# Performance work log

Hardware: AMD Instinct MI355X
Metric: run time of the kernel (lower is better)

The kernel has to match this reference:

```python
"""Hybrid bidirectional encoder block: parallel gated merge of a short gated convolution
mixer and a bidirectional gated DeltaNet linear-attention mixer, with adaLN conditioning.

Inputs:
  x            (BATCH, SEQ, D_MODEL)      residual stream
  c            (BATCH, D_MODEL)           per-sequence conditioning vector
  per-layer parameters stacked on a leading DEPTH axis
Output:
  y            (BATCH, SEQ, D_MODEL)      final-RMSNormed residual stream
"""
import jax, jax.numpy as jnp
from jax import lax
import numpy as np

D_MODEL = 1024
BATCH = 2
SEQ = 8192
DEPTH = 1

D_CONV = D_MODEL
CONV_A_WIDTH = 3
GDN_HEADS = D_MODEL // 128
HEAD_K = 128
HEAD_V = 128
KEY_DIM = GDN_HEADS * HEAD_K
VAL_DIM = GDN_HEADS * HEAD_V
CONV_QKV_WIDTH = 5
N_DIR = 2
CHUNK = 64
NORM_EPS = 1e-6
L2_EPS = 1e-6
SPLITS = (D_CONV, D_CONV, D_CONV, D_CONV,
          KEY_DIM, KEY_DIM, VAL_DIM, VAL_DIM,
          N_DIR * GDN_HEADS, N_DIR * GDN_HEADS,
          D_MODEL, D_MODEL)
N_IN = sum(SPLITS)


def rmsnorm(x, w):
    xf = x.astype(jnp.float32)
    y = xf * lax.rsqrt(jnp.mean(xf * xf, axis=-1, keepdims=True) + NORM_EPS)
    return (y * w.astype(jnp.float32)).astype(x.dtype)


def l2norm(x):
    return x * lax.rsqrt(jnp.sum(x * x, axis=-1, keepdims=True) + L2_EPS)


def dwconv_centred(x, w):
    k = w.shape[0]
    return lax.conv_general_dilated(
        x, w[:, None, :].astype(x.dtype), window_strides=(1,),
        padding=[(k // 2, k // 2)], dimension_numbers=('NWC', 'WIO', 'NWC'),
        feature_group_count=x.shape[-1])


def gated_delta_chunked(q, k, v, g, beta):
    """Gated delta rule S_t = a_t S_{t-1}(I - b_t k_t k_t^T) + b_t v_t k_t^T, o_t = S_t q_t.
    q, k: (B, H, S, dk) l2-normalised; v: (B, H, S, dv); g: (B, H, S) log-decay; beta: (B, H, S).
    Returns (B, H, S, dv). All float32."""
    bsz, nh, slen, dk = q.shape
    dv = v.shape[-1]
    nc = slen // CHUNK
    q = q * (dk ** -0.5)
    q = q.reshape(bsz, nh, nc, CHUNK, dk)
    k = k.reshape(bsz, nh, nc, CHUNK, dk)
    v = v.reshape(bsz, nh, nc, CHUNK, dv)
    beta = beta.reshape(bsz, nh, nc, CHUNK)
    g = jnp.cumsum(g.reshape(bsz, nh, nc, CHUNK), axis=-1)
    idx = jnp.arange(CHUNK)
    incl = idx[:, None] >= idx[None, :]
    strict = idx[:, None] > idx[None, :]
    diff = g[..., :, None] - g[..., None, :]
    decay = jnp.where(incl, jnp.exp(jnp.where(incl, diff, 0.0)), 0.0)
    kk = jnp.einsum('bhnid,bhnjd->bhnij', k, k)
    lower = jnp.where(strict, beta[..., :, None] * kk * decay, 0.0)
    eye = jnp.eye(CHUNK, dtype=q.dtype)
    tmat = lax.linalg.triangular_solve(eye + lower, jnp.broadcast_to(eye, lower.shape),
                                       left_side=True, lower=True, unit_diagonal=True)
    eg = jnp.exp(g)
    u = jnp.einsum('bhnij,bhnjd->bhnid', tmat, v * beta[..., None])
    w = jnp.einsum('bhnij,bhnjd->bhnid', tmat, k * (beta * eg)[..., None])
    a_qk = jnp.einsum('bhnid,bhnjd->bhnij', q, k) * decay
    q_dec = q * eg[..., None]
    g_last = g[..., -1]
    k_dec = k * jnp.exp(g_last[..., None] - g)[..., None]
    gl = jnp.exp(g_last)
    xs = tuple(jnp.moveaxis(t, 2, 0) for t in (q_dec, k_dec, u, w, a_qk, gl))

    def step(state, inp):
        qd, kd, uu, ww, aqk, gll = inp
        v_new = uu - jnp.einsum('bhcd,bhde->bhce', ww, state)
        o = jnp.einsum('bhcd,bhde->bhce', qd, state) + jnp.einsum('bhij,bhje->bhie', aqk, v_new)
        state = state * gll[..., None, None] + jnp.einsum('bhcd,bhce->bhde', kd, v_new)
        return state, o

    state0 = jnp.zeros((bsz, nh, dk, dv), jnp.float32)
    _, o = lax.scan(step, state0, xs)
    return jnp.moveaxis(o, 0, 2).reshape(bsz, nh, slen, dv)


def setup_inputs(seed: int = 0) -> dict:
    key = jax.random.key(seed)
    ks = jax.random.split(key, 16)
    f32 = jnp.float32
    x = jax.random.normal(ks[0], (BATCH, SEQ, D_MODEL), f32)
    c = jax.random.normal(ks[1], (BATCH, D_MODEL), f32)
    w_ada = jax.random.normal(ks[2], (DEPTH, D_MODEL, 3 * D_MODEL), f32) * D_MODEL ** -0.5
    b_ada = jax.random.normal(ks[3], (DEPTH, 3 * D_MODEL), f32) * 0.02
    norm_w = 1.0 + 0.01 * jax.random.normal(ks[4], (DEPTH, D_MODEL), f32)
    w_in = jax.random.normal(ks[5], (DEPTH, D_MODEL, N_IN), f32) * D_MODEL ** -0.5
    conv_a_w = jax.random.normal(ks[6], (DEPTH, CONV_A_WIDTH, D_CONV), f32) * CONV_A_WIDTH ** -0.5
    conv_qkv_w = jax.random.normal(ks[7], (DEPTH, CONV_QKV_WIDTH, 2 * KEY_DIM + VAL_DIM), f32) * CONV_QKV_WIDTH ** -0.5
    a_log = jnp.log(jax.random.uniform(ks[8], (DEPTH, N_DIR, GDN_HEADS), f32, 1.0, 16.0))
    dt = jnp.exp(jax.random.uniform(ks[9], (DEPTH, N_DIR, GDN_HEADS), f32,
                                    float(np.log(1e-3)), float(np.log(1e-1))))
    dt_bias = dt + jnp.log(-jnp.expm1(-dt))
    gdn_norm_w = 1.0 + 0.01 * jax.random.normal(ks[10], (DEPTH, HEAD_V), f32)
    w_pa = jax.random.normal(ks[11], (DEPTH, D_CONV, D_MODEL), f32) * D_CONV ** -0.5
    w_pb = jax.random.normal(ks[12], (DEPTH, VAL_DIM, D_MODEL), f32) * VAL_DIM ** -0.5
    w_o = jax.random.normal(ks[13], (DEPTH, D_MODEL, D_MODEL), f32) * D_MODEL ** -0.5
    final_norm_w = 1.0 + 0.01 * jax.random.normal(ks[14], (D_MODEL,), f32)
    return {"x": x, "c": c, "w_ada": w_ada, "b_ada": b_ada, "norm_w": norm_w, "w_in": w_in,
            "conv_a_w": conv_a_w, "conv_qkv_w": conv_qkv_w, "a_log": a_log, "dt_bias": dt_bias,
            "gdn_norm_w": gdn_norm_w, "w_pa": w_pa, "w_pb": w_pb, "w_o": w_o,
            "final_norm_w": final_norm_w}


def reference(x, c, w_ada, b_ada, norm_w, w_in, conv_a_w, conv_qkv_w, a_log, dt_bias,
              gdn_norm_w, w_pa, w_pb, w_o, final_norm_w):
    bsz, slen, _ = x.shape
    dt_ = x.dtype
    split_pts = [int(p) for p in np.cumsum(SPLITS)[:-1]]
    for l in range(DEPTH):
        mod = jax.nn.silu(c) @ w_ada[l] + b_ada[l]
        shift, scale, gate = jnp.split(mod, 3, axis=-1)
        h = rmsnorm(x, norm_w[l]) * (1.0 + scale[:, None, :]) + shift[:, None, :]

        proj = h @ w_in[l]
        (a_bg, a_cg, a_x, a_z, q, k, v, z_b, a_raw, b_raw,
         gate_a_raw, gate_b_raw) = jnp.split(proj, split_pts, axis=-1)

        ya = a_cg * dwconv_centred(a_bg * a_x, conv_a_w[l])
        ya = ya * jax.nn.silu(a_z)
        ya = ya @ w_pa[l]

        qkv = jax.nn.silu(dwconv_centred(jnp.concatenate([q, k, v], axis=-1), conv_qkv_w[l]))
        q, k, v = jnp.split(qkv, [KEY_DIM, 2 * KEY_DIM], axis=-1)
        q = l2norm(q.astype(jnp.float32).reshape(bsz, slen, GDN_HEADS, HEAD_K))
        k = l2norm(k.astype(jnp.float32).reshape(bsz, slen, GDN_HEADS, HEAD_K))
        v = v.astype(jnp.float32).reshape(bsz, slen, GDN_HEADS, HEAD_V)
        a_raw = a_raw.astype(jnp.float32).reshape(bsz, slen, N_DIR, GDN_HEADS)
        b_raw = b_raw.astype(jnp.float32).reshape(bsz, slen, N_DIR, GDN_HEADS)
        g = -jnp.exp(a_log[l].astype(jnp.float32)) * jax.nn.softplus(a_raw + dt_bias[l].astype(jnp.float32))
        beta = jax.nn.sigmoid(b_raw)
        q2 = jnp.concatenate([q, jnp.flip(q, 1)], axis=2)
        k2 = jnp.concatenate([k, jnp.flip(k, 1)], axis=2)
        v2 = jnp.concatenate([v, jnp.flip(v, 1)], axis=2)
        g2 = jnp.concatenate([g[:, :, 0], jnp.flip(g[:, :, 1], 1)], axis=2)
        b2 = jnp.concatenate([beta[:, :, 0], jnp.flip(beta[:, :, 1], 1)], axis=2)
        o = gated_delta_chunked(jnp.swapaxes(q2, 1, 2), jnp.swapaxes(k2, 1, 2),
                                jnp.swapaxes(v2, 1, 2), jnp.swapaxes(g2, 1, 2),
                                jnp.swapaxes(b2, 1, 2))
        o = o[:, :GDN_HEADS] + jnp.flip(o[:, GDN_HEADS:], axis=2)
        o = jnp.swapaxes(o, 1, 2)
        o = o * lax.rsqrt(jnp.mean(o * o, axis=-1, keepdims=True) + NORM_EPS) * gdn_norm_w[l].astype(jnp.float32)
        z = z_b.astype(jnp.float32).reshape(bsz, slen, GDN_HEADS, HEAD_V)
        yb = (o * jax.nn.silu(z)).reshape(bsz, slen, VAL_DIM).astype(dt_)
        yb = yb @ w_pb[l]

        merged = jax.nn.sigmoid(gate_a_raw) * ya + jax.nn.sigmoid(gate_b_raw) * yb
        x = x + gate[:, None, :] * (merged @ w_o[l])
    return rmsnorm(x, final_norm_w)
```

## Files before the change

kernel.hip:

```cpp
#include <hip/hip_runtime.h>
#include <hip/hip_cooperative_groups.h>
#include <cstdio>
#include <cstdint>
namespace cg = cooperative_groups;

#define DI __device__ __forceinline__
#define PG8_LAS __attribute__((address_space(3)))
typedef unsigned short bf16_t;
typedef short bf16x8 __attribute__((ext_vector_type(8)));
typedef float f32x4 __attribute__((ext_vector_type(4)));
typedef float f32x2 __attribute__((ext_vector_type(2)));
typedef unsigned u32x4 __attribute__((ext_vector_type(4)));
typedef unsigned u32x2 __attribute__((ext_vector_type(2)));

namespace pg8 {
constexpr int BM = 256, BK = 64, HALF = 128, HTB = HALF * BK * 2, STAGE_BYTES = 8 * HTB, NXCD = 8, WGM = 8;
__host__ __device__ __forceinline__ int lds_byte(int r, int c) { const int st = (r >> 4) * 2 + (c >> 5), rr = r & 15, cc = c & 31, ob = rr * 64 + cc * 2; return st * 1024 + (ob ^ (((ob >> 9) & 1) << 5)); }
__host__ __device__ __forceinline__ void stage_rc(int b, int& R, int& C) { const int st = b / 1024, sb = b % 1024, swz = sb ^ (((sb >> 9) & 1) << 5); R = (st >> 1) * 16 + swz / 64; C = (st & 1) * 32 + (swz % 64) / 2; }
__host__ __device__ __forceinline__ int perm32(int rho) { const int n = rho >> 4, i = rho & 15; return 8 * (i >> 2) + 4 * n + (i & 3); }
struct Unit { int pm, pn; };
struct Gemm { const bf16_t* A; const bf16_t* Bt; int M, N, K; };
struct StaticOrder {
    int nM, nN, nwg, G, c;
    __host__ __device__ void init(int M, int N, int G_, int c_) { nM = M / BM; nN = N / BM; nwg = nM * nN; G = G_; c = c_; }
// ... 213 lines not shown
};
struct EpiB {
    static constexpr bool PERM = true, AFTER_DRAIN = false;
    bf16_t* QKV;
    DI void operator()(const f32x4 (&acc)[2][2][4][2], const pg8::Unit& u, int wr, int wc, int fr, int fq) const {
        const int row0 = u.pm * 256 + wr * 64 + fr, pn = u.pn;
        bf16_t* O = QKV + (size_t)(pn >> 2) * (UNIT / 2) + (size_t)(256 * (pn & 3) + 32 * wc + 8 * fq);
#pragma unroll
        for (int ai = 0; ai < 2; ++ai)
#pragma unroll
            for (int m = 0; m < 4; ++m)
#pragma unroll
                for (int bj = 0; bj < 2; ++bj) {
                    const f32x4 v0 = acc[ai][bj][m][0], v1 = acc[ai][bj][m][1];
                    u32x4 w; w.x = cvt_pk_bf16(v0[0], v0[1]); w.y = cvt_pk_bf16(v0[2], v0[3]); w.z = cvt_pk_bf16(v1[0], v1[1]); w.w = cvt_pk_bf16(v1[2], v1[3]);
                    store_wt16(O + (size_t)(row0 + ai * 128 + m * 16) * D + bj * 128, w);
                }
    }
};
struct EpiYa {
    static constexpr bool PERM = true, AFTER_DRAIN = false;
    bf16_t* SGA;
    DI void operator()(const f32x4 (&acc)[2][2][4][2], const pg8::Unit& u, int wr, int wc, int fr, int fq) const {
        const int row0 = u.pm * 256 + wr * 64 + fr; bf16_t* O = SGA + (size_t)(256 * u.pn + 32 * wc + 8 * fq);
#pragma unroll
        for (int ai = 0; ai < 2; ++ai)
#pragma unroll
            for (int m = 0; m < 4; ++m)
#pragma unroll
                for (int bj = 0; bj < 2; ++bj) {
                    u32x4* p = (u32x4*)(O + (size_t)(row0 + ai * 128 + m * 16) * D + bj * 128);
                    const u32x4 s = *p; const f32x4 v0 = acc[ai][bj][m][0], v1 = acc[ai][bj][m][1];
                    u32x4 w; w.x = cvt_pk_bf16(bf_lo(s.x) * v0[0], bf_hi(s.x) * v0[1]); w.y = cvt_pk_bf16(bf_lo(s.y) * v0[2], bf_hi(s.y) * v0[3]);
                    w.z = cvt_pk_bf16(bf_lo(s.z) * v1[0], bf_hi(s.z) * v1[1]); w.w = cvt_pk_bf16(bf_lo(s.w) * v1[2], bf_hi(s.w) * v1[3]);
                    *p = w;
                }
    }
};
struct EpiYb {
    static constexpr bool PERM = true, AFTER_DRAIN = false;
    bf16_t* MA; const bf16_t* SGB;
    DI void operator()(const f32x4 (&acc)[2][2][4][2], const pg8::Unit& u, int wr, int wc, int fr, int fq) const {
        const int row0 = u.pm * 256 + wr * 64 + fr; const size_t c0 = (size_t)(256 * u.pn + 32 * wc + 8 * fq);
#pragma unroll
        for (int ai = 0; ai < 2; ++ai)
#pragma unroll
            for (int m = 0; m < 4; ++m)
#pragma unroll
                for (int bj = 0; bj < 2; ++bj) {
                    const size_t off = (size_t)(row0 + ai * 128 + m * 16) * D + bj * 128 + c0;
                    u32x4* p = (u32x4*)(MA + off); const u32x4 a = *p; const u32x4 s = *(const u32x4*)(SGB + off);
                    const f32x4 v0 = acc[ai][bj][m][0], v1 = acc[ai][bj][m][1];
                    u32x4 w; w.x = cvt_pk_bf16(bf_lo(a.x) + bf_lo(s.x) * v0[0], bf_hi(a.x) + bf_hi(s.x) * v0[1]); w.y = cvt_pk_bf16(bf_lo(a.y) + bf_lo(s.y) * v0[2], bf_hi(a.y) + bf_hi(s.y) * v0[3]);
                    w.z = cvt_pk_bf16(bf_lo(a.z) + bf_lo(s.z) * v1[0], bf_hi(a.z) + bf_hi(s.z) * v1[1]); w.w = cvt_pk_bf16(bf_lo(a.w) + bf_lo(s.w) * v1[2], bf_hi(a.w) + bf_hi(s.w) * v1[3]);
                    store_wt16(p, w);
                }
    }
};
struct EpiOut {
    static constexpr bool PERM = true, AFTER_DRAIN = false;
    const float* X; const float* GATE; float* XN;
    DI void operator()(const f32x4 (&acc)[2][2][4][2], const pg8::Unit& u, int wr, int wc, int fr, int fq) const {
        const int row0 = u.pm * 256 + wr * 64 + fr; const int c0 = 256 * u.pn + 32 * wc + 8 * fq;
        const float* gp = GATE + (size_t)((u.pm * 256) / SEQ) * D + c0;
        f32x4 gt[2][2];
#pragma unroll
        for (int bj = 0; bj < 2; ++bj) { gt[bj][0] = *(const f32x4*)(gp + bj * 128); gt[bj][1] = *(const f32x4*)(gp + bj * 128 + 4); }
#pragma unroll
        for (int ai = 0; ai < 2; ++ai)
#pragma unroll
            for (int m = 0; m < 4; ++m)
#pragma unroll
                for (int bj = 0; bj < 2; ++bj) {
                    const size_t off = (size_t)(row0 + ai * 128 + m * 16) * D + bj * 128 + c0;
                    const f32x4 x0 = *(const f32x4*)(X + off), x1 = *(const f32x4*)(X + off + 4);
                    *(f32x4*)(XN + off) = x0 + gt[bj][0] * acc[ai][bj][m][0]; *(f32x4*)(XN + off + 4) = x1 + gt[bj][1] * acc[ai][bj][m][1];
                }
    }
};

constexpr size_t WS_PCNT = 255 * MiB + 336 * 1024;
constexpr size_t WS_PSS = 255 * MiB + 512 * 1024;
constexpr size_t WS_PCNT3 = 255 * MiB + 368 * 1024;
constexpr size_t WS_PCNT2 = 255 * MiB + 352 * 1024;
struct EpiOutFused {
    static constexpr bool PERM = true, AFTER_DRAIN = true;
    const float* X; const float* GATE; const float* FW; float* OUT; float* PSS; unsigned* PCNT;
    DI void operator()(const f32x4 (&)[2][2][4][2], const pg8::Unit&, int, int, int, int) const {}
    DI void fused(f32x4 (&acc)[2][2][4][2], const pg8::Unit& u, int wr, int wc, int fr, int fq, PG8_LAS unsigned char* lds, int wid, int lane) const {
        PG8_LAS float* P = (PG8_LAS float*)lds;
        PG8_LAS float* S = (PG8_LAS float*)(lds + 4096);
        const int row0 = u.pm * 256 + wr * 64 + fr; const int c0 = 256 * u.pn + 32 * wc + 8 * fq;
        const float* gp = GATE + (size_t)((u.pm * 256) / SEQ) * D + c0;
        f32x4 gt[2][2];
#pragma unroll
        for (int bj = 0; bj < 2; ++bj) { gt[bj][0] = *(const f32x4*)(gp + bj * 128); gt[bj][1] = *(const f32x4*)(gp + bj * 128 + 4); }
#pragma unroll
        for (int ai = 0; ai < 2; ++ai)
#pragma unroll
            for (int m = 0; m < 4; ++m) {
                float s = 0.f;
#pragma unroll
                for (int bj = 0; bj < 2; ++bj) {
                    const size_t off = (size_t)(row0 + ai * 128 + m * 16) * D + bj * 128 + c0;
                    const f32x4 v0 = __builtin_nontemporal_load((const f32x4*)(X + off)) + gt[bj][0] * acc[ai][bj][m][0], v1 = __builtin_nontemporal_load((const f32x4*)(X + off + 4)) + gt[bj][1] * acc[ai][bj][m][1];
                    acc[ai][bj][m][0] = v0; acc[ai][bj][m][1] = v1;
                    s += (v0[0] * v0[0] + v0[1] * v0[1]) + (v0[2] * v0[2] + v0[3] * v0[3]) + (v1[0] * v1[0] + v1[1] * v1[1]) + (v1[2] * v1[2] + v1[3] * v1[3]);
                }
                s += __shfl_xor(s, 16); s += __shfl_xor(s, 32);
                if (fq == 0) P[(ai * 128 + wr * 64 + m * 16 + fr) * 4 + wc] = s;
                if (m & 1) __builtin_amdgcn_sched_barrier(0);
            }
        asm volatile("s_waitcnt lgkmcnt(0)" ::: "memory"); __builtin_amdgcn_s_barrier(); asm volatile("" ::: "memory");
        const int row = wid * 32 + (lane & 31);
        if (lane < 32) {
            const float t = (P[row * 4 + 0] + P[row * 4 + 1]) + (P[row * 4 + 2] + P[row * 4 + 3]);
            __hip_atomic_store(PSS + (size_t)(u.pm * 256 + row) * 4 + u.pn, t, __ATOMIC_RELAXED, __HIP_MEMORY_SCOPE_AGENT);
        }
        asm volatile("s_waitcnt vmcnt(0)" ::: "memory");
        if (lane == 0) __hip_atomic_fetch_add(PCNT + 64 * u.pm, 1u, __ATOMIC_RELAXED, __HIP_MEMORY_SCOPE_AGENT);
        if (wid == 0) {
            unsigned sp = 0;
            while ((unsigned)__builtin_amdgcn_readfirstlane(__hip_atomic_load(PCNT + 64 * u.pm, __ATOMIC_RELAXED, __HIP_MEMORY_SCOPE_AGENT)) < 32u) { __builtin_amdgcn_s_sleep(2); if (++sp > (1u << 22)) break; }
            __builtin_amdgcn_fence(__ATOMIC_ACQUIRE, "agent");
        }
        asm volatile("s_waitcnt vmcnt(0) lgkmcnt(0)" ::: "memory"); __builtin_amdgcn_s_barrier(); asm volatile("" ::: "memory");
        if (lane < 32) {
            const float* ps = PSS + (size_t)(u.pm * 256 + row) * 4; float t = 0.f;
#pragma unroll
            for (int k = 0; k < 4; ++k) t += __hip_atomic_load(ps + k, __ATOMIC_RELAXED, __HIP_MEMORY_SCOPE_AGENT);
            S[row] = rsqrtf(t * (1.f / D) + NORM_EPS);
        }
        asm volatile("s_waitcnt vmcnt(0) lgkmcnt(0)" ::: "memory"); __builtin_amdgcn_s_barrier(); asm volatile("" ::: "memory");
        f32x4 fw[2][2];
#pragma unroll
        for (int bj = 0; bj < 2; ++bj) { fw[bj][0] = *(const f32x4*)(FW + c0 + bj * 128); fw[bj][1] = *(const f32x4*)(FW + c0 + bj * 128 + 4); }
#pragma unroll
        for (int ai = 0; ai < 2; ++ai)
#pragma unroll
            for (int m = 0; m < 4; ++m) {
                const float rs = S[ai * 128 + wr * 64 + m * 16 + fr];
#pragma unroll
                for (int bj = 0; bj < 2; ++bj) {
                    const size_t off = (size_t)(row0 + ai * 128 + m * 16) * D + bj * 128 + c0;
                    __builtin_nontemporal_store(acc[ai][bj][m][0] * rs * fw[bj][0], (f32x4*)(OUT + off)); __builtin_nontemporal_store(acc[ai][bj][m][1] * rs * fw[bj][1], (f32x4*)(OUT + off + 4));
                }
            }
    }
};

struct TwoGemmOrder {
    pg8::StaticOrder so;
    DI bool next(int i, pg8::Unit& u) const { if (i >= 2) return false; if (!so.next(0, u)) return false; if (i == 1) { u.pm += 256; u.pn += 4; } return true; }
    DI void a_ready(const pg8::Unit&) const {}
    DI void done(const pg8::Unit&) const {}
};
struct EpiYaYb {
    static constexpr bool PERM = true, AFTER_DRAIN = false;
    bf16_t* MA; const bf16_t* SGB;
    DI void operator()(const f32x4 (&acc)[2][2][4][2], const pg8::Unit& u, int wr, int wc, int fr, int fq) const {
        if (u.pn < 4) { EpiYa e{MA}; e(acc, u, wr, wc, fr, fq); }
        else { EpiYb e{MA, SGB}; pg8::Unit v; v.pm = u.pm - 256; v.pn = u.pn - 4; e(acc, v, wr, wc, fr, fq); }
    }
};

DI void p0_transpose_item(const float* W, int N, bf16_t* WT, int rg, int kg, int lane, bool is_win) {
    const int d = rg * 64 + lane; const int s = is_win ? win_src_col(d) : d; const int k0 = kg * 64;
    bf16_t* o = WT + (size_t)d * D + k0;
    if (s < 0) {
#pragma unroll
        for (int kk = 0; kk < 8; ++kk) *(u32x4*)(o + 8 * kk) = (u32x4){0u, 0u, 0u, 0u};
        return;
    }
    const float* w = W + (size_t)k0 * N + s;
    float v[64];
#pragma unroll
    for (int j = 0; j < 64; ++j) v[j] = __builtin_nontemporal_load(w + (size_t)j * N);
#pragma unroll
    for (int kk = 0; kk < 8; ++kk) {
        u32x4 p; p.x = cvt_pk_bf16(v[8 * kk], v[8 * kk + 1]); p.y = cvt_pk_bf16(v[8 * kk + 2], v[8 * kk + 3]); p.z = cvt_pk_bf16(v[8 * kk + 4], v[8 * kk + 5]); p.w = cvt_pk_bf16(v[8 * kk + 6], v[8 * kk + 7]);
        *(u32x4*)(o + 8 * kk) = p;
    }
}
DI void phase0(const Params& p, int gw, int NGW, int lane) {
    unsigned char* ws = p.ws;
    constexpr int I_WIN = (NPAD / 64) * 16, I_SQ = 16 * 16, I_MOD = 48 * 8, NITEMS = I_WIN + 3 * I_SQ + I_MOD;
    for (int it = gw; it < NITEMS; it += NGW) {
        int r = it;
        if (r < I_WIN) { p0_transpose_item(p.in[5], NIN, (bf16_t*)(ws + WS_WIN), r >> 4, r & 15, lane, true); continue; } r -= I_WIN;
        if (r < I_SQ) { p0_transpose_item(p.in[11], D, (bf16_t*)(ws + WS_WPA), r >> 4, r & 15, lane, false); continue; } r -= I_SQ;
        if (r < I_SQ) { p0_transpose_item(p.in[12], D, (bf16_t*)(ws + WS_WPB), r >> 4, r & 15, lane, false); continue; } r -= I_SQ;
        if (r < I_SQ) { p0_transpose_item(p.in[13], D, (bf16_t*)(ws + WS_WO), r >> 4, r & 15, lane, false); continue; } r -= I_SQ;
        const int cgp = r >> 3, ks = r & 7; const float* c = p.in[1]; const float* wa = p.in[2] + (size_t)(ks * 128) * 3072 + cgp * 64 + lane;
        float a0 = 0.f, a1 = 0.f;
#pragma unroll
        for (int k0 = 0; k0 < 128; k0 += 32) {
            float wv[32];
#pragma unroll
            for (int k = 0; k < 32; ++k) wv[k] = __builtin_nontemporal_load(wa + (size_t)(k0 + k) * 3072);
#pragma unroll
            for (int k = 0; k < 32; ++k) { a0 += siluf_(c[ks * 128 + k0 + k]) * wv[k]; a1 += siluf_(c[D + ks * 128 + k0 + k]) * wv[k]; }
        }
        float* mp = (float*)(ws + WS_MODP) + (size_t)ks * 2 * 3072 + cgp * 64 + lane;
        mp[0] = a0; mp[3072] = a1;
    }
}
DI void phase1(const Params& p, float* ldsf, int gw, int NGW, int lane, int tid) {
    const float* modp = (const float*)(p.ws + WS_MODP); const float* b_ada = p.in[3]; const float* nw = p.in[4];
    float* s_tab = ldsf;
    float* a_tab = ldsf + 2048;
    for (int idx = tid; idx < 2 * 2048; idx += NTHREADS) {
        const int b = idx >> 11, j = idx & 2047; float s = b_ada[j];
#pragma unroll
        for (int q = 0; q < 8; ++q) s += modp[(size_t)q * 2 * 3072 + b * 3072 + j];
        if (j < 1024) s_tab[b * 1024 + j] = s; else a_tab[b * 1024 + j - 1024] = nw[j - 1024] * (1.f + s);
    }
    if (blockIdx.x == 0) {
        float* modf = (float*)(p.ws + WS_MODF);
        for (int idx = tid; idx < 2 * 1024; idx += NTHREADS) {
            const int b = idx >> 10, j = idx & 1023; float s = b_ada[2048 + j];
#pragma unroll
            for (int q = 0; q < 8; ++q) s += modp[(size_t)q * 2 * 3072 + b * 3072 + 2048 + j];
            modf[b * 1024 + j] = s;
        }
    }
    __syncthreads();
    bf16_t* H = (bf16_t*)(p.ws + 0 * UNIT);
    for (int m0 = gw; m0 < M; m0 += 2 * NGW) {
        const int m1 = m0 + NGW < M ? m0 + NGW : m0;
        f32x4 v[2][4]; float s[2] = {0.f, 0.f};
#pragma unroll
        for (int u = 0; u < 2; ++u) { const f32x4* xr = (const f32x4*)(p.in[0] + (size_t)(u ? m1 : m0) * D) + lane;
#pragma unroll
            for (int j = 0; j < 4; ++j) v[u][j] = __builtin_nontemporal_load(xr + 64 * j); }
#pragma unroll
        for (int u = 0; u < 2; ++u) {
#pragma unroll
            for (int j = 0; j < 4; ++j) s[u] += (v[u][j].x * v[u][j].x + v[u][j].y * v[u][j].y) + (v[u][j].z * v[u][j].z + v[u][j].w * v[u][j].w);
            const int m = u ? m1 : m0; const int b = m / SEQ;
            const float rstd = rsqrtf(wave_sum(s[u]) * (1.f / D) + NORM_EPS);
            u32x2* o = (u32x2*)(H + (size_t)m * D) + lane;
#pragma unroll
            for (int j = 0; j < 4; ++j) {
                const f32x4 a = *(const f32x4*)(a_tab + b * 1024 + 4 * lane + 256 * j), sh = *(const f32x4*)(s_tab + b * 1024 + 4 * lane + 256 * j);
                const f32x4 hh = v[u][j] * rstd * a + sh;
                u32x2 w; w.x = cvt_pk_bf16(hh.x, hh.y); w.y = cvt_pk_bf16(hh.z, hh.w); o[64 * j] = w;
            }
        }
    }
    __syncthreads();
}
DI void ab_item(const Params& p, int item, int lane) {
    unsigned char* ws = p.ws; const int il = lane & 15, q = lane >> 4;
    const bf16_t* Hr = (const bf16_t*)(ws + 0 * UNIT) + (size_t)(item * 16 + il) * D + 8 * q;
    const bf16_t* W0 = (const bf16_t*)(ws + WS_WIN) + (size_t)(10240 + il) * D + 8 * q; const bf16_t* W1 = W0 + (size_t)16 * D;
    f32x4 a0 = {0.f, 0.f, 0.f, 0.f}, a1 = {0.f, 0.f, 0.f, 0.f};
#pragma unroll 8
    for (int ks = 0; ks < 32; ++ks) { const bf16x8 hf = *(const bf16x8*)(Hr + 32 * ks);
        a0 = __builtin_amdgcn_mfma_f32_16x16x32_bf16(hf, *(const bf16x8*)(W0 + 32 * ks), a0, 0, 0, 0); a1 = __builtin_amdgcn_mfma_f32_16x16x32_bf16(hf, *(const bf16x8*)(W1 + 32 * ks), a1, 0, 0, 0); }
    float* AB = (float*)(ws + WS_AB) + (size_t)(item * 16 + 4 * q) * 32 + il;
#pragma unroll
    for (int r = 0; r < 4; ++r) { AB[r * 32] = a0[r]; AB[r * 32 + 16] = a1[r]; }
}
DI void phase3_item(const Params& p, int item, int lane) {
    unsigned char* ws = p.ws;
    const bf16_t* Qr = (const bf16_t*)(ws + 1 * UNIT); const bf16_t* Kr = (const bf16_t*)(ws + 2 * UNIT); const bf16_t* Vr = (const bf16_t*)(ws + 3 * UNIT);
    bf16_t* Qn = (bf16_t*)(ws + 4 * UNIT); bf16_t* Kn = (bf16_t*)(ws + 5 * UNIT); bf16_t* Vc = (bf16_t*)p.out;
    const int tg = item & 255, h = (item >> 8) & 7, b = item >> 11; const int t_base = tg * 32; const size_t rb = (size_t)b * SEQ;
    const int col = h * 128 + 2 * lane; const int pcol = h * 128 + permpos(2 * lane);
    const float* cw = p.in[7];
    f32x2 wq[5], wk[5], wv[5];
#pragma unroll
    for (int j = 0; j < 5; ++j) { wq[j] = *(const f32x2*)(cw + j * 3072 + col); wk[j] = *(const f32x2*)(cw + j * 3072 + 1024 + col); wv[j] = *(const f32x2*)(cw + j * 3072 + 2048 + col); }
#pragma unroll
    for (int hf = 0; hf < 2; ++hf) {
        unsigned rq[20], rk[20], rv[20];
#pragma unroll
        for (int j = 0; j < 20; ++j) {
            const int t = t_base + 16 * hf - 2 + j; const bool ok = (t >= 0) && (t < SEQ); const int tc = t < 0 ? 0 : (t >= SEQ ? SEQ - 1 : t);
            const size_t off = (rb + tc) * D + col;
            const unsigned a0 = *(const unsigned*)(Qr + off), a1 = *(const unsigned*)(Kr + off), a2 = *(const unsigned*)(Vr + off);
            rq[j] = ok ? a0 : 0u; rk[j] = ok ? a1 : 0u; rv[j] = ok ? a2 : 0u;
        }
#pragma unroll
        for (int t16 = 0; t16 < 16; ++t16) {
            const int tt = 16 * hf + t16, t = t_base + tt;
            float q0 = 0.f, q1 = 0.f, k0 = 0.f, k1 = 0.f, v0 = 0.f, v1 = 0.f;
#pragma unroll
            for (int j = 0; j < 5; ++j) { q0 += wq[j].x * bf_lo(rq[t16 + j]); q1 += wq[j].y * bf_hi(rq[t16 + j]); k0 += wk[j].x * bf_lo(rk[t16 + j]); k1 += wk[j].y * bf_hi(rk[t16 + j]); v0 += wv[j].x * bf_lo(rv[t16 + j]); v1 += wv[j].y * bf_hi(rv[t16 + j]); }
            q0 = siluf_(q0); q1 = siluf_(q1); k0 = siluf_(k0); k1 = siluf_(k1); v0 = siluf_(v0); v1 = siluf_(v1);
            const float rq_ = rsqrtf(wave_sum(q0 * q0 + q1 * q1) + L2_EPS) * 0.08838834764831845f, rk_ = rsqrtf(wave_sum(k0 * k0 + k1 * k1) + L2_EPS);
            q0 *= rq_; q1 *= rq_; k0 *= rk_; k1 *= rk_;
            const size_t ro = (rb + t) * D;
            *(unsigned*)(Qn + ro + pcol) = cvt_pk_bf16(q0, q1); *(unsigned*)(Kn + ro + pcol) = cvt_pk_bf16(k0, k1); *(unsigned*)(Vc + ro + col) = cvt_pk_bf16(v0, v1);
        }
    }
    { const int i = lane & 31, dir = lane >> 5; const size_t row = rb + t_base + i; const float* AB = (const float*)(ws + WS_AB);
      const float a_raw = AB[row * 32 + dir * 8 + h], b_raw = AB[row * 32 + 16 + dir * 8 + h];
      const float g = -__expf(p.in[8][dir * 8 + h]) * softplusf_(a_raw + p.in[9][dir * 8 + h]);
      ((float*)(ws + WS_G))[row * 16 + dir * 8 + h] = g; ((float*)(ws + WS_BETA))[row * 16 + dir * 8 + h] = sigmoidf_(b_raw); }
}
DI void naive_scan(const Params& p, float* ldsw, int task, int lane) {
    unsigned char* ws = p.ws;
    const bf16_t* Qn = (const bf16_t*)(ws + 4 * UNIT); const bf16_t* Kn = (const bf16_t*)(ws + 5 * UNIT); const bf16_t* Vc = (const bf16_t*)p.out;
    const float* G = (const float*)(ws + WS_G); const float* BE = (const float*)(ws + WS_BETA);
    const int chain = task >> 1, b = chain >> 4, dir = (chain >> 3) & 1, h = chain & 7, e = (task & 1) * 64 + lane;
    bf16_t* O = (dir ? (bf16_t*)(p.out) + (size_t)M * D : (bf16_t*)(ws + 3 * UNIT));
    float* kb = ldsw; float* qb = ldsw + 128;
    float P[128];
#pragma unroll
    for (int d = 0; d < 128; ++d) P[d] = 0.f;
    for (int n = 0; n < SEQ; ++n) {
        const int t = dir ? SEQ - 1 - n : n; const size_t row = (size_t)b * SEQ + t;
        const unsigned ku = *(const unsigned*)(Kn + row * D + h * 128 + 2 * lane), qu = *(const unsigned*)(Qn + row * D + h * 128 + 2 * lane);
        const float v = bf1(Vc[row * D + h * 128 + e]); const float al = __expf(G[row * 16 + dir * 8 + h]), be = BE[row * 16 + dir * 8 + h];
        kb[2 * lane] = bf_lo(ku); kb[2 * lane + 1] = bf_hi(ku); qb[2 * lane] = bf_lo(qu); qb[2 * lane + 1] = bf_hi(qu);
        asm volatile("s_waitcnt lgkmcnt(0)" ::: "memory");
        float sk = 0.f;
#pragma unroll
        for (int d4 = 0; d4 < 32; ++d4) { if ((d4 & 3) == 0) __builtin_amdgcn_sched_barrier(0); const f32x4 k4 = *(const f32x4*)(kb + 4 * d4); sk += P[4 * d4] * k4.x + P[4 * d4 + 1] * k4.y + P[4 * d4 + 2] * k4.z + P[4 * d4 + 3] * k4.w; }
        const float vn = be * (v - al * sk); float o = 0.f;
#pragma unroll
        for (int d4 = 0; d4 < 32; ++d4) { if ((d4 & 3) == 0) __builtin_amdgcn_sched_barrier(0); const f32x4 k4 = *(const f32x4*)(kb + 4 * d4), q4 = *(const f32x4*)(qb + 4 * d4);
            P[4 * d4] = al * P[4 * d4] + k4.x * vn; P[4 * d4 + 1] = al * P[4 * d4 + 1] + k4.y * vn; P[4 * d4 + 2] = al * P[4 * d4 + 2] + k4.z * vn; P[4 * d4 + 3] = al * P[4 * d4 + 3] + k4.w * vn;
            o += P[4 * d4] * q4.x + P[4 * d4 + 1] * q4.y + P[4 * d4 + 2] * q4.z + P[4 * d4 + 3] * q4.w; }
        O[row * D + h * 128 + e] = (bf16_t)(cvt_pk_bf16(o, 0.f) & 0xffffu);
        asm volatile("s_waitcnt lgkmcnt(0)" ::: "memory");
    }
}
// ... 440 lines not shown
#define XB_XSUB(j)  (1280 + 64 * (j))
#define XB_XGEN(j)  (2304 + 64 * (j))
#define XB_TOP      3328
#define XB_TOPGEN   3392
#define XCD_BAR_WORDS 3456
#define XB_SPIN_CAP (1u << 18)
#define LAS __attribute__((address_space(3)))

__device__ __forceinline__ unsigned xb_ld(unsigned* p)              { return __hip_atomic_load(p, __ATOMIC_RELAXED, __HIP_MEMORY_SCOPE_AGENT); }
__device__ __forceinline__ unsigned xb_add(unsigned* p, unsigned v) { return __hip_atomic_fetch_add(p, v, __ATOMIC_RELAXED, __HIP_MEMORY_SCOPE_AGENT); }
__device__ __forceinline__ unsigned xb_xcc_id() { return (unsigned)__builtin_amdgcn_s_getreg((3 << 11) | 20) & 0xFu; }
#define XB_SPIN(cond, bar) do { unsigned _sp = 0; while (cond) { __builtin_amdgcn_s_sleep(1); \
    if ((++_sp & 255u) == 0u) { if (xb_ld(&(bar)[XB_TMO])) break; if (_sp > XB_SPIN_CAP) { atomicAdd(&(bar)[XB_TMO], 1u); break; } } } } while (0)

struct XcdBarrier {
    unsigned* bar; unsigned x;
    volatile LAS unsigned* st;
};

__device__ __forceinline__ XcdBarrier xcd_barrier_post(unsigned* bar, volatile LAS unsigned* st) {
    XcdBarrier b; b.bar = bar; b.x = xb_xcc_id(); b.st = st;
    if (threadIdx.x == 0) (void)xb_add(&bar[XB_XCNT(b.x)], 1u);
    return b;
}
__device__ __forceinline__ void xcd_barrier_complete(unsigned* bar, unsigned x, unsigned& nloc, unsigned& nx) {
    const unsigned G = gridDim.x * gridDim.y * gridDim.z;
    unsigned sum, cnt, mine, sp = 0u;
    for (;;) {
        sum = 0u; cnt = 0u; mine = 0u;
#pragma unroll
        for (unsigned j = 0; j < 16; ++j) { const unsigned c = xb_ld(&bar[XB_XCNT(j)]); sum += c; cnt += (c > 0u) ? 1u : 0u; mine = (j == x) ? c : mine; }
        if (sum == G) break;
        __builtin_amdgcn_s_sleep(1);
        if ((++sp & 255u) == 0u) { if (xb_ld(&bar[XB_TMO])) break; if (sp > XB_SPIN_CAP) { atomicAdd(&bar[XB_TMO], 1u); break; } }
    }
    nloc = mine > 0u ? mine : 1u; nx = cnt > 0u ? cnt : 1u;
}

__device__ __forceinline__ void xcd_barrier(const XcdBarrier& b) {
    asm volatile("s_waitcnt vmcnt(0)" ::: "memory");
    __syncthreads();
    if (threadIdx.x == 0) {
        unsigned* bar = b.bar;
        __builtin_amdgcn_s_waitcnt(0);
        unsigned nloc = b.st[0], nx = b.st[1];
        if (nloc == 0u) { xcd_barrier_complete(bar, b.x, nloc, nx); b.st[0] = nloc; b.st[1] = nx; }
        const unsigned old = xb_add(&bar[XB_XSUB(b.x)], 1u);
        const unsigned gen = old / nloc;
        if (old + 1u == (gen + 1u) * nloc) {
            __builtin_amdgcn_fence(__ATOMIC_RELEASE, "agent");
            asm volatile("s_waitcnt vmcnt(0)" ::: "memory");
            const unsigned og = xb_add(&bar[XB_TOP], 1u);
            const unsigned tg = og / nx;
            if (og + 1u == (tg + 1u) * nx) xb_add(&bar[XB_TOPGEN], 1u);
            else XB_SPIN(xb_ld(&bar[XB_TOPGEN]) == tg, bar);
            __builtin_amdgcn_fence(__ATOMIC_ACQUIRE, "agent");
            xb_add(&bar[XB_XGEN(b.x)], 1u);
            asm volatile("s_waitcnt vmcnt(0)" ::: "memory");
        } else {
            XB_SPIN(xb_ld(&bar[XB_XGEN(b.x)]) == gen, bar);
            __builtin_amdgcn_fence(__ATOMIC_ACQUIRE, "agent");
            asm volatile("s_waitcnt vmcnt(0)" ::: "memory");
        }
    }
    __syncthreads();
}


constexpr size_t WS_BAR = 255 * MiB + 320 * 1024;
DI int fresh_tid() { int t = threadIdx.x; asm volatile("" : "+v"(t)); return t; }
#define IDS const int tid = fresh_tid(), lane = tid & 63, wave = __builtin_amdgcn_readfirstlane(tid >> 6); const int G = gridDim.x, bx = blockIdx.x; \
    const int gw = bx * NWAVES + wave, NGW = G * NWAVES, gtid = bx * NTHREADS + tid, NGT = G * NTHREADS; (void)lane; (void)gw; (void)NGW; (void)gtid; (void)NGT; (void)wave;
__global__ void __launch_bounds__(NTHREADS, 2) fwd_kernel(Params p) {
    extern __shared__ __attribute__((aligned(16))) unsigned char lds[];
    cg::grid_group grid = cg::this_grid();
    PG8_LAS unsigned char* ldsl = (PG8_LAS unsigned char*)lds;
    if (threadIdx.x < 4) ((PG8_LAS unsigned*)(ldsl + (LDS_BYTES - 256)))[threadIdx.x] = 0u;
    __syncthreads();
    const XcdBarrier bar = xcd_barrier_post((unsigned*)(PP().ws + WS_BAR), (volatile PG8_LAS unsigned*)(ldsl + (LDS_BYTES - 256)));

    { IDS phase0(PP(), gw, NGW, lane); }
    if (PP().ws == nullptr) grid.sync();
    xcd_barrier(bar);
    { IDS phase1(PP(), (float*)lds, gw, NGW, lane, tid); }
    xcd_barrier(bar);
    {
        const Params q = PP(); unsigned char* ws = q.ws; bf16_t* WIN = (bf16_t*)(ws + WS_WIN); const int G = gridDim.x, bx = blockIdx.x;
        pg8::Gemm g{(const bf16_t*)(ws + 0 * UNIT), WIN + (size_t)ROWS_A * D, M, NB_TILES * 256, D}; pg8::StaticOrder S; S.init(M, NB_TILES * 256, G, bx);
        EpiB E{(bf16_t*)(ws + 1 * UNIT)};
        pg8::gemm_phase<EpiB, pg8::StaticOrder, true, true>(ldsl, g, S, E);
    }
    { IDS for (int it = gw; it < M / 16; it += NGW) ab_item(PP(), it, lane); }
    xcd_barrier(bar);
    { IDS for (int it = gw; it < 4096; it += NGW) phase3_item(PP(), it, lane); }
    xcd_barrier(bar);
    { IDS for (int it = gw; it < 4096; it += NGW) chunk_prep_item(PP(), (float*)(lds + wave * 16384), it, lane); }
    xcd_barrier(bar);
    for (int tk = blockIdx.x; tk < 256; tk += gridDim.x) { const int t2 = fresh_tid(); scan_task(PP(), ldsl, (tk & 7) + 8 * (tk >> 6), (tk >> 3) & 7, t2, __builtin_amdgcn_readfirstlane(t2 >> 6), t2 & 63); __syncthreads(); }
    xcd_barrier(bar);
    {
        const Params q = PP(); unsigned char* ws = q.ws; bf16_t* WIN = (bf16_t*)(ws + WS_WIN); const int G = gridDim.x, bx = blockIdx.x;
        pg8::Gemm g{(const bf16_t*)(ws + 0 * UNIT), WIN, M, NA_TILES * 256, D}; pg8::StaticOrder S; S.init(M, NA_TILES * 256, G, bx);
        EpiA E{(bf16_t*)(ws + 1 * UNIT), (bf16_t*)(ws + 4 * UNIT)};
        pg8::gemm_phase<EpiA, pg8::StaticOrder, true, true>(ldsl, g, S, E);
    }
    if (gridDim.x == 256) {
        IDS
        pg8::StaticOrder S7; S7.init(M, D, G, bx); pg8::Unit u7; (void)S7.next(0, u7);
        unsigned* cntA = (unsigned*)(PP().ws + WS_PCNT3);
        asm volatile("s_waitcnt vmcnt(0)" ::: "memory");
        __syncthreads();
        if (threadIdx.x == 0) __hip_atomic_fetch_add(cntA + 64 * u7.pm, 1u, __ATOMIC_RELAXED, __HIP_MEMORY_SCOPE_AGENT);
        if (threadIdx.x < 64) {
            const int plo = u7.pm > 0 ? u7.pm - 1 : 0, phi = u7.pm < 63 ? u7.pm + 1 : 63;
            for (int pp = plo; pp <= phi; ++pp) { unsigned sp = 0;
                while ((unsigned)__builtin_amdgcn_readfirstlane(__hip_atomic_load(cntA + 64 * pp, __ATOMIC_RELAXED, __HIP_MEMORY_SCOPE_AGENT)) < 4u) { __builtin_amdgcn_s_sleep(2); if (++sp > (1u << 22)) break; } }
            __builtin_amdgcn_fence(__ATOMIC_ACQUIRE, "agent");
        }
        asm volatile("s_waitcnt vmcnt(0) lgkmcnt(0)" ::: "memory");
        __syncthreads();
        phase7_panel(PP(), u7.pm, u7.pn, tid, lane, wave);
    } else {
        xcd_barrier(bar);
        { IDS phase7(PP(), gw, NGW, lane, gtid, NGT); }
    }
    xcd_barrier(bar);
    if (gridDim.x == 256) {
        const Params q = PP(); unsigned char* ws = q.ws; const int G = gridDim.x, bx = blockIdx.x;
        static_assert(6 * UNIT - 2 * UNIT == (size_t)256 * 256 * D * 2 && WS_WPB - WS_WPA == (size_t)4 * 256 * D * 2, "TwoGemmOrder address arithmetic");
        TwoGemmOrder S; S.so.init(M, D, G, bx);
        pg8::Gemm g{(const bf16_t*)(ws + 2 * UNIT), (const bf16_t*)(ws + WS_WPA), M, D, D}; EpiYaYb E{(bf16_t*)(ws + 4 * UNIT), (const bf16_t*)(ws + 5 * UNIT)};
        pg8::gemm_phase<EpiYaYb, TwoGemmOrder, true, true>(ldsl, g, S, E);
    } else {
        const Params q = PP(); unsigned char* ws = q.ws; const int G = gridDim.x, bx = blockIdx.x;
        pg8::StaticOrder S; S.init(M, D, G, bx);
        { pg8::Gemm g{(const bf16_t*)(ws + 2 * UNIT), (const bf16_t*)(ws + WS_WPA), M, D, D}; EpiYa E{(bf16_t*)(ws + 4 * UNIT)};
          pg8::gemm_phase<EpiYa, pg8::StaticOrder, true, true>(ldsl, g, S, E); }
        { pg8::Gemm g{(const bf16_t*)(ws + 6 * UNIT), (const bf16_t*)(ws + WS_WPB), M, D, D}; EpiYb E{(bf16_t*)(ws + 4 * UNIT), (const bf16_t*)(ws + 5 * UNIT)};
          pg8::gemm_phase<EpiYb, pg8::StaticOrder, true, true>(ldsl, g, S, E); }
    }
    if (gridDim.x == 256) {
        pg8::StaticOrder S; S.init(M, D, (int)gridDim.x, (int)blockIdx.x); pg8::Unit u; (void)S.next(0, u);
        unsigned* cnt = (unsigned*)(PP().ws + WS_PCNT2) + 64 * u.pm;
        asm volatile("s_waitcnt vmcnt(0)" ::: "memory");
        __syncthreads();
        if (threadIdx.x == 0) __hip_atomic_fetch_add(cnt, 1u, __ATOMIC_RELAXED, __HIP_MEMORY_SCOPE_AGENT);
        if (threadIdx.x < 64) {
            unsigned sp = 0;
            while ((unsigned)__builtin_amdgcn_readfirstlane(__hip_atomic_load(cnt, __ATOMIC_RELAXED, __HIP_MEMORY_SCOPE_AGENT)) < 4u) { __builtin_amdgcn_s_sleep(2); if (++sp > (1u << 22)) break; }
            __builtin_amdgcn_fence(__ATOMIC_ACQUIRE, "agent");
        }
        asm volatile("s_waitcnt vmcnt(0) lgkmcnt(0)" ::: "memory");
        __syncthreads();
    } else {
        xcd_barrier(bar);
    }
    if (gridDim.x == 256) {
        const Params q = PP(); unsigned char* ws = q.ws; const int G = gridDim.x, bx = blockIdx.x;
        pg8::Gemm g{(const bf16_t*)(ws + 4 * UNIT), (const bf16_t*)(ws + WS_WO), M, D, D}; pg8::StaticOrder S; S.init(M, D, G, bx);
        EpiOutFused E{q.in[0], (const float*)(ws + WS_MODF), q.in[14], q.out, (float*)(ws + WS_PSS), (unsigned*)(ws + WS_PCNT)};
        pg8::gemm_phase<EpiOutFused, pg8::StaticOrder, true, true>(ldsl, g, S, E);
    } else {
        {
            const Params q = PP(); unsigned char* ws = q.ws; const int G = gridDim.x, bx = blockIdx.x;
            pg8::Gemm g{(const bf16_t*)(ws + 4 * UNIT), (const bf16_t*)(ws + WS_WO), M, D, D}; pg8::StaticOrder S; S.init(M, D, G, bx);
            EpiOut E{q.in[0], (const float*)(ws + WS_MODF), (float*)(ws + 0 * UNIT)};
            pg8::gemm_phase<EpiOut, pg8::StaticOrder, true, true>(ldsl, g, S, E);
        }
        xcd_barrier(bar);
        { IDS phase10(PP(), gw, NGW, lane); }
    }
}

extern "C" void kernel_launch(void* const* d_in, const int* in_sizes, int n_in, void* d_out, int out_size, void* d_ws, size_t ws_size, hipStream_t stream) {
    static int grid = 0;
    if (grid == 0) {
        int dev = 0, cus = 0, per_cu = 0;
        if (n_in != 15 || out_size != M * D || ws_size < 256 * MiB) { fprintf(stderr, "kernel_launch: unexpected shapes (n_in %d out %d ws %zu)\n", n_in, out_size, ws_size); grid = -1; return; }
        hipGetDevice(&dev); hipDeviceGetAttribute(&cus, hipDeviceAttributeMultiprocessorCount, dev);
        if (hipFuncSetAttribute((const void*)fwd_kernel, hipFuncAttributeMaxDynamicSharedMemorySize, LDS_BYTES) != hipSuccess) { fprintf(stderr, "kernel_launch: hipFuncSetAttribute failed\n"); grid = -1; return; }
        hipOccupancyMaxActiveBlocksPerMultiprocessor(&per_cu, (const void*)fwd_kernel, NTHREADS, LDS_BYTES);
        if (per_cu < 1) { fprintf(stderr, "kernel_launch: occupancy query says %d blocks/CU\n", per_cu); per_cu = 1; }
        (void)hipGetLastError();
        grid = cus;
    }
    if (grid < 0) return;
    if (hipMemsetAsync((char*)d_ws + WS_BAR, 0, 65536, stream) != hipSuccess) { fprintf(stderr, "kernel_launch: memset of barrier words failed\n"); return; }
    Params p{};
    for (int i = 0; i < 15; ++i) p.in[i] = (const float*)d_in[i];
    p.out = (float*)d_out; p.ws = (unsigned char*)d_ws;
    void* args[] = {&p};
    hipError_t e = hipLaunchCooperativeKernel((const void*)fwd_kernel, dim3(grid), dim3(NTHREADS), args, LDS_BYTES, stream);
    if (e != hipSuccess) fprintf(stderr, "cooperative launch failed: %s (grid %d)\n", hipGetErrorString(e), grid);
}
```

Baseline: 796.0 us.

## Replace grid barrier after adaLN norm with per-row-tile counters

On the 256-block path, each block normalises exactly the rows its first GEMM tile needs (a 256-row panel split across four blocks). It then signals a per-panel counter and waits only for the other three blocks of that panel instead of a full grid barrier. The ab_item work is likewise bound to each block's tile. The goal is to remove a global barrier and let the GEMM start as soon as its input panel is ready. The cost is spin-wait polling, atomic stores for the activations, and a larger memset of the barrier region.

New measurement: 778.6 us. 1.02x faster.

```diff
diff --git a/kernel.hip b/kernel.hip
--- a/kernel.hip
+++ b/kernel.hip
@@ -319,6 +319,7 @@
 constexpr size_t WS_PCNT = 255 * MiB + 336 * 1024;
 constexpr size_t WS_PSS = 255 * MiB + 512 * 1024;
 constexpr size_t WS_PCNT3 = 255 * MiB + 368 * 1024;
+constexpr size_t WS_PCNT4 = 255 * MiB + 384 * 1024;
 constexpr size_t WS_PCNT2 = 255 * MiB + 352 * 1024;
 struct EpiOutFused {
     static constexpr bool PERM = true, AFTER_DRAIN = true;
@@ -442,7 +443,7 @@
         mp[0] = a0; mp[3072] = a1;
     }
 }
-DI void phase1(const Params& p, float* ldsf, int gw, int NGW, int lane, int tid) {
+DI void phase1(const Params& p, float* ldsf, int gw, int NGW, int lane, int tid, int row_base) {
     const float* modp = (const float*)(p.ws + WS_MODP); const float* b_ada = p.in[3]; const float* nw = p.in[4];
     float* s_tab = ldsf;
     float* a_tab = ldsf + 2048;
@@ -463,8 +464,9 @@
     }
     __syncthreads();
     bf16_t* H = (bf16_t*)(p.ws + 0 * UNIT);
-    for (int m0 = gw; m0 < M; m0 += 2 * NGW) {
-        const int m1 = m0 + NGW < M ? m0 + NGW : m0;
+    const bool pmode = row_base >= 0; const int pw = (tid >> 6) * 8;
+    for (int m0 = pmode ? row_base + pw : gw; pmode ? (m0 < row_base + pw + 8) : (m0 < M); m0 += pmode ? 2 : 2 * NGW) {
+        const int m1 = pmode ? m0 + 1 : (m0 + NGW < M ? m0 + NGW : m0);
         f32x4 v[2][4]; float s[2] = {0.f, 0.f};
 #pragma unroll
         for (int u = 0; u < 2; ++u) { const f32x4* xr = (const f32x4*)(p.in[0] + (size_t)(u ? m1 : m0) * D) + lane;
@@ -481,7 +483,8 @@
             for (int j = 0; j < 4; ++j) {
                 const f32x4 a = *(const f32x4*)(a_tab + b * 1024 + 4 * lane + 256 * j), sh = *(const f32x4*)(s_tab + b * 1024 + 4 * lane + 256 * j);
                 const f32x4 hh = v[u][j] * rstd * a + sh;
-                u32x2 w; w.x = cvt_pk_bf16(hh.x, hh.y); w.y = cvt_pk_bf16(hh.z, hh.w); o[64 * j] = w;
+                u32x2 w; w.x = cvt_pk_bf16(hh.x, hh.y); w.y = cvt_pk_bf16(hh.z, hh.w);
+                __hip_atomic_store((unsigned long long*)(o + 64 * j), ((unsigned long long)w.y << 32) | w.x, __ATOMIC_RELAXED, __HIP_MEMORY_SCOPE_AGENT);
             }
         }
     }
@@ -1088,15 +1091,36 @@
     { IDS phase0(PP(), gw, NGW, lane); }
     if (PP().ws == nullptr) grid.sync();
     xcd_barrier(bar);
-    { IDS phase1(PP(), (float*)lds, gw, NGW, lane, tid); }
-    xcd_barrier(bar);
+    if (gridDim.x == 256) {
+        IDS
+        pg8::StaticOrder S1; S1.init(M, D, G, bx); pg8::Unit u1; (void)S1.next(0, u1);
+        phase1(PP(), (float*)lds, gw, NGW, lane, tid, 256 * u1.pm + 64 * u1.pn);
+        unsigned* cnt = (unsigned*)(PP().ws + WS_PCNT4) + 64 * u1.pm;
+        asm volatile("s_waitcnt vmcnt(0)" ::: "memory");
+        __syncthreads();
+        if (threadIdx.x == 0) __hip_atomic_fetch_add(cnt, 1u, __ATOMIC_RELAXED, __HIP_MEMORY_SCOPE_AGENT);
+        if (threadIdx.x < 64) {
+            unsigned sp = 0;
+            while ((unsigned)__builtin_amdgcn_readfirstlane(__hip_atomic_load(cnt, __ATOMIC_RELAXED, __HIP_MEMORY_SCOPE_AGENT)) < 4u) { __builtin_amdgcn_s_sleep(2); if (++sp > (1u << 22)) break; }
+            __builtin_amdgcn_fence(__ATOMIC_ACQUIRE, "agent");
+        }
+        asm volatile("s_waitcnt vmcnt(0) lgkmcnt(0)" ::: "memory");
+        __syncthreads();
+    } else {
+        { IDS phase1(PP(), (float*)lds, gw, NGW, lane, tid, -1); }
+        xcd_barrier(bar);
+    }
     {
         const Params q = PP(); unsigned char* ws = q.ws; bf16_t* WIN = (bf16_t*)(ws + WS_WIN); const int G = gridDim.x, bx = blockIdx.x;
         pg8::Gemm g{(const bf16_t*)(ws + 0 * UNIT), WIN + (size_t)ROWS_A * D, M, NB_TILES * 256, D}; pg8::StaticOrder S; S.init(M, NB_TILES * 256, G, bx);
         EpiB E{(bf16_t*)(ws + 1 * UNIT)};
         pg8::gemm_phase<EpiB, pg8::StaticOrder, true, true>(ldsl, g, S, E);
     }
-    { IDS for (int it = gw; it < M / 16; it += NGW) ab_item(PP(), it, lane); }
+    if (gridDim.x == 256) {
+        IDS
+        pg8::StaticOrder S1; S1.init(M, D, G, bx); pg8::Unit u1; (void)S1.next(0, u1);
+        if (wave < 4) ab_item(PP(), 16 * u1.pm + 4 * u1.pn + wave, lane);
+    } else { IDS for (int it = gw; it < M / 16; it += NGW) ab_item(PP(), it, lane); }
     xcd_barrier(bar);
     { IDS for (int it = gw; it < 4096; it += NGW) phase3_item(PP(), it, lane); }
     xcd_barrier(bar);
@@ -1191,7 +1215,7 @@
         grid = cus;
     }
     if (grid < 0) return;
-    if (hipMemsetAsync((char*)d_ws + WS_BAR, 0, 65536, stream) != hipSuccess) { fprintf(stderr, "kernel_launch: memset of barrier words failed\n"); return; }
+    if (hipMemsetAsync((char*)d_ws + WS_BAR, 0, 81920, stream) != hipSuccess) { fprintf(stderr, "kernel_launch: memset of barrier words failed\n"); return; }
     Params p{};
     for (int i = 0; i < 15; ++i) p.in[i] = (const float*)d_in[i];
     p.out = (float*)d_out; p.ws = (unsigned char*)d_ws;
```
